# Performance work log

Measured on AMD Instinct MI355X. Metric: run time of the kernel, lower is better.

Reference implementation:

```python
import math
import jax, jax.numpy as jnp
from jax import lax

D_MODEL = 2048
BATCH = 4
SEQ = 2048
DEPTH = 2
DEC_BATCH = 128
DEC_SEQ = 8
PAST_LEN = 16384

N_MIXERS = 2
N_RET = (DEPTH + 1) // 2
N_GDN = DEPTH // 2
RET_HEADS = D_MODEL // 256
RET_DK = D_MODEL // RET_HEADS
RET_DV = 2 * D_MODEL // RET_HEADS
RET_QK = RET_HEADS * RET_DK
RET_V = RET_HEADS * RET_DV
RET_IN = 2 * RET_QK + 2 * RET_V
ROPE_BASE = 10000.0
GDN_DK = 128
GDN_DV = 128
GDN_K_HEADS = D_MODEL // 128
GDN_V_HEADS = 2 * GDN_K_HEADS
GDN_QK = GDN_K_HEADS * GDN_DK
GDN_V = GDN_V_HEADS * GDN_DV
GDN_CONV_CH = 2 * GDN_QK + GDN_V
GDN_IN = GDN_CONV_CH + GDN_V + 2 * GDN_V_HEADS
CONV_W = 4
D_FF = 5632
FFN_RES = 0.5
N_SUB = 3
CHUNK = 64
EPS = 1e-6


def rmsnorm(x, w=None):
    xf = x.astype(jnp.float32)
    y = xf * lax.rsqrt(jnp.mean(xf * xf, -1, keepdims=True) + EPS)
    if w is not None:
        y = y * w.astype(jnp.float32)
    return y.astype(x.dtype)


def l2norm(x):
    return x * lax.rsqrt(jnp.sum(x * x, -1, keepdims=True) + EPS)


def swiglu(h, w_gu, w_down):
    gate, up = jnp.split(h @ w_gu, 2, axis=-1)
    return (jax.nn.silu(gate) * up) @ w_down


def adaln_in(x, mod, j, w):
    return rmsnorm(x, w) * (1 + mod[:, j, 1]) + mod[:, j, 0]


def adaln_out(y, mod, j, w):
    return mod[:, j, 2] * rmsnorm(y, w)


def rotary(x, pos):
    half = x.shape[-1] // 2
    inv = 1.0 / (ROPE_BASE ** jnp.linspace(0.0, 1.0, half, dtype=jnp.float32))
    ang = pos.astype(jnp.float32)[:, None] * inv[None, :]
    cos = jnp.cos(ang)[None, :, None, :]
    sin = jnp.sin(ang)[None, :, None, :]
    x1, x2 = x[..., :half], x[..., half:]
    return jnp.concatenate([x1 * cos - x2 * sin, x1 * sin + x2 * cos], axis=-1)


def to_chunks(t, n, c):
    b, _, h = t.shape[:3]
    t = t.reshape((b, n, c, h) + t.shape[3:])
    perm = (1, 0, 3, 2) + tuple(range(4, t.ndim))
    return t.transpose(perm)


def from_chunks(t):
    n, b, h, c, d = t.shape
    return t.transpose(1, 0, 3, 2, 4).reshape(b, n * c, h, d)


def retention_chunked(q, k, v, s0):
    _, L, H, _ = q.shape
    C = math.gcd(CHUNK, L)
    N = L // C
    log_g = jnp.log1p(-jnp.exp2(-5.0 - jnp.arange(H, dtype=jnp.float32)))
    idx = jnp.arange(C, dtype=jnp.float32)
    diff = idx[:, None] - idx[None, :]
    causal = diff >= 0
    dmask = jnp.where(causal[None], jnp.exp(log_g[:, None, None] * jnp.where(causal, diff, 0.0)[None]), 0.0)
    q_decay = jnp.exp(log_g[:, None] * (idx[None, :] + 1.0))[None, :, :, None]
    k_decay = jnp.exp(log_g[:, None] * (C - 1.0 - idx)[None, :])[None, :, :, None]
    chunk_decay = jnp.exp(log_g * C)[None, :, None, None]

    def step(s, inp):
        qi, ki, vi = inp
        scores = jnp.einsum('bhid,bhjd->bhij', qi, ki) * dmask
        o = jnp.einsum('bhij,bhjv->bhiv', scores, vi) + jnp.einsum('bhid,bhdv->bhiv', qi, s) * q_decay
        s = s * chunk_decay + jnp.einsum('bhjd,bhjv->bhdv', ki * k_decay, vi)
        return s, o

    s_fin, out = lax.scan(step, s0, (to_chunks(q, N, C), to_chunks(k, N, C), to_chunks(v, N, C)))
    return from_chunks(out), s_fin


def retention_mixer(h, w_in, w_out, s0, pos0):
    B, L, _ = h.shape
    f32 = jnp.float32
    q, k, v, g = jnp.split(h @ w_in, [RET_QK, 2 * RET_QK, 2 * RET_QK + RET_V], axis=-1)
    pos = pos0 + jnp.arange(L)
    q = rotary(q.reshape(B, L, RET_HEADS, RET_DK).astype(f32), pos) * (RET_DK ** -0.5)
    k = rotary(k.reshape(B, L, RET_HEADS, RET_DK).astype(f32), pos)
    v = v.reshape(B, L, RET_HEADS, RET_DV).astype(f32)
    o, s = retention_chunked(q, k, v, s0.astype(f32))
    o = rmsnorm(o).reshape(B, L, RET_V)
    o = jax.nn.silu(g.astype(f32)) * o
    return o.astype(h.dtype) @ w_out, s.astype(s0.dtype)


def causal_conv(u, buf, w):
    L = u.shape[1]
    full = jnp.concatenate([buf.astype(u.dtype), u], axis=1)
    out = full[:, 0:L] * w[0]
    for j in range(1, CONV_W):
        out = out + full[:, j:j + L] * w[j]
    return jax.nn.silu(out), full[:, -(CONV_W - 1):]


def gated_delta_chunked(q, k, v, g, beta, s0):
    _, L, H, dk = q.shape
    dv = v.shape[-1]
    C = math.gcd(CHUNK, L)
    N = L // C
    qc, kc, vc = to_chunks(q, N, C), to_chunks(k, N, C), to_chunks(v, N, C)
    bc = to_chunks(beta, N, C)[..., None]
    gc = jnp.cumsum(to_chunks(g, N, C), axis=-1)
    tri = jnp.tril(jnp.ones((C, C), dtype=bool))
    strict = jnp.tril(jnp.ones((C, C), dtype=bool), -1)
    decay = jnp.exp(jnp.where(tri, gc[..., :, None] - gc[..., None, :], -jnp.inf))
    kb = kc * bc
    lmat = jnp.where(strict, jnp.einsum('nbhid,nbhjd->nbhij', kb, kc) * decay, 0.0)
    a_mat = lmat + jnp.eye(C, dtype=lmat.dtype)
    rhs = jnp.concatenate([vc * bc, kb * jnp.exp(gc)[..., None]], axis=-1)
    sol = lax.linalg.triangular_solve(a_mat, rhs, left_side=True, lower=True, unit_diagonal=True)
    uc, wc = sol[..., :dv], sol[..., dv:]
    attn = jnp.where(tri, jnp.einsum('nbhid,nbhjd->nbhij', qc, kc) * decay, 0.0)

    def step(s, inp):
        qi, ki, ui, wi, gi, ai = inp
        v_new = ui - jnp.einsum('bhcd,bhdv->bhcv', wi, s)
        o = jnp.einsum('bhcd,bhdv->bhcv', qi * jnp.exp(gi)[..., None], s) + jnp.einsum('bhij,bhjv->bhiv', ai, v_new)
        g_last = gi[..., -1:]
        s = s * jnp.exp(g_last)[..., None] + jnp.einsum('bhcd,bhcv->bhdv', ki * jnp.exp(g_last - gi)[..., None], v_new)
        return s, o

    s_fin, out = lax.scan(step, s0, (qc, kc, uc, wc, gc, attn))
    return from_chunks(out), s_fin


def gdn_mixer(h, w_in, conv_w, a_log, dt_bias, norm_w, w_out, s0, buf0):
    B, L, _ = h.shape
    f32 = jnp.float32
    qkv, z, a, b = jnp.split(h @ w_in, [GDN_CONV_CH, GDN_CONV_CH + GDN_V, GDN_CONV_CH + GDN_V + GDN_V_HEADS], axis=-1)
    qkv_c, buf = causal_conv(qkv, buf0, conv_w)
    q, k, v = jnp.split(qkv_c.astype(f32), [GDN_QK, 2 * GDN_QK], axis=-1)
    rep = GDN_V_HEADS // GDN_K_HEADS
    q = jnp.repeat(l2norm(q.reshape(B, L, GDN_K_HEADS, GDN_DK)), rep, axis=2) * (GDN_DK ** -0.5)
    k = jnp.repeat(l2norm(k.reshape(B, L, GDN_K_HEADS, GDN_DK)), rep, axis=2)
    v = v.reshape(B, L, GDN_V_HEADS, GDN_DV)
    g = -jnp.exp(a_log.astype(f32)) * jax.nn.softplus(a.astype(f32) + dt_bias.astype(f32))
    beta = jax.nn.sigmoid(b.astype(f32))
    o, s = gated_delta_chunked(q, k, v, g, beta, s0.astype(f32))
    o = rmsnorm(o, norm_w) * jax.nn.silu(z.reshape(B, L, GDN_V_HEADS, GDN_DV).astype(f32))
    return o.reshape(B, L, GDN_V).astype(h.dtype) @ w_out, s.astype(s0.dtype), buf.astype(buf0.dtype)


def trunk(x, c, pos0, ret_state, gdn_state, conv_state, w_ada, b_ada, norm_pre, norm_post,
          ffn_w_gu, ffn_w_down, ret_w_in, ret_w_out, gdn_w_in, gdn_conv_w, gdn_a_log,
          gdn_dt_bias, gdn_norm_w, gdn_w_out):
    B = x.shape[0]
    cs = jax.nn.silu(c)
    new_ret, new_gdn, new_conv = [], [], []
    for i in range(DEPTH):
        mod = (cs @ w_ada[i] + b_ada[i]).reshape(B, N_SUB, 3, 1, D_MODEL)
        h = adaln_in(x, mod, 0, norm_pre[i, 0])
        x = x + FFN_RES * adaln_out(swiglu(h, ffn_w_gu[i, 0], ffn_w_down[i, 0]), mod, 0, norm_post[i, 0])
        h = adaln_in(x, mod, 1, norm_pre[i, 1])
        r = i // N_MIXERS
        if i % N_MIXERS == 0:
            y, s = retention_mixer(h, ret_w_in[r], ret_w_out[r], ret_state[r], pos0)
            new_ret.append(s)
        else:
            y, s, buf = gdn_mixer(h, gdn_w_in[r], gdn_conv_w[r], gdn_a_log[r], gdn_dt_bias[r],
                                  gdn_norm_w[r], gdn_w_out[r], gdn_state[r], conv_state[r])
            new_gdn.append(s)
            new_conv.append(buf)
        x = x + adaln_out(y, mod, 1, norm_post[i, 1])
        h = adaln_in(x, mod, 2, norm_pre[i, 2])
        x = x + FFN_RES * adaln_out(swiglu(h, ffn_w_gu[i, 1], ffn_w_down[i, 1]), mod, 2, norm_post[i, 2])
    return x, jnp.stack(new_ret), jnp.stack(new_gdn), jnp.stack(new_conv)


def setup_inputs(seed: int = 0) -> dict:
    key = jax.random.key(seed)
    ks = jax.random.split(key, 24)
    f32 = jnp.float32
    nrm = lambda k, shape, s: jax.random.normal(k, shape, f32) * s
    dt = jnp.exp(jax.random.uniform(ks[20], (N_GDN, GDN_V_HEADS), f32, math.log(0.001), math.log(0.1)))
    return {
        'x_prompt': nrm(ks[0], (BATCH, SEQ, D_MODEL), 1.0),
        'x_sample': nrm(ks[1], (DEC_BATCH, DEC_SEQ, D_MODEL), 1.0),
        'c_prompt': nrm(ks[2], (BATCH, D_MODEL), 1.0),
        'c_sample': nrm(ks[3], (DEC_BATCH, D_MODEL), 1.0),
        'state_ret': nrm(ks[4], (N_RET, DEC_BATCH, RET_HEADS, RET_DK, RET_DV), 1.0),
        'state_gdn': nrm(ks[5], (N_GDN, DEC_BATCH, GDN_V_HEADS, GDN_DK, GDN_DV), 0.3),
        'state_conv': nrm(ks[6], (N_GDN, DEC_BATCH, CONV_W - 1, GDN_CONV_CH), 1.0),
        'w_ada': nrm(ks[7], (DEPTH, D_MODEL, N_SUB * 3 * D_MODEL), D_MODEL ** -0.5),
        'b_ada': nrm(ks[8], (DEPTH, N_SUB * 3 * D_MODEL), 0.02),
        'norm_pre': 1.0 + nrm(ks[9], (DEPTH, N_SUB, D_MODEL), 0.05),
        'norm_post': 1.0 + nrm(ks[10], (DEPTH, N_SUB, D_MODEL), 0.05),
        'ffn_w_gu': nrm(ks[11], (DEPTH, 2, D_MODEL, 2 * D_FF), D_MODEL ** -0.5),
        'ffn_w_down': nrm(ks[12], (DEPTH, 2, D_FF, D_MODEL), D_FF ** -0.5),
        'ret_w_in': nrm(ks[13], (N_RET, D_MODEL, RET_IN), D_MODEL ** -0.5),
        'ret_w_out': nrm(ks[14], (N_RET, RET_V, D_MODEL), RET_V ** -0.5),
        'gdn_w_in': nrm(ks[15], (N_GDN, D_MODEL, GDN_IN), D_MODEL ** -0.5),
        'gdn_conv_w': nrm(ks[16], (N_GDN, CONV_W, GDN_CONV_CH), CONV_W ** -0.5),
        'gdn_a_log': jnp.log(jax.random.uniform(ks[17], (N_GDN, GDN_V_HEADS), f32, 1.0, 16.0)),
        'gdn_dt_bias': dt + jnp.log(-jnp.expm1(-dt)),
        'gdn_norm_w': 1.0 + nrm(ks[18], (N_GDN, GDN_DV), 0.05),
        'gdn_w_out': nrm(ks[19], (N_GDN, GDN_V, D_MODEL), GDN_V ** -0.5),
    }


def reference(x_prompt, x_sample, c_prompt, c_sample, state_ret, state_gdn, state_conv,
              w_ada, b_ada, norm_pre, norm_post, ffn_w_gu, ffn_w_down, ret_w_in, ret_w_out,
              gdn_w_in, gdn_conv_w, gdn_a_log, gdn_dt_bias, gdn_norm_w, gdn_w_out):
    B = x_prompt.shape[0]
    dt = x_prompt.dtype
    ret0 = jnp.zeros((N_RET, B, RET_HEADS, RET_DK, RET_DV), dt)
    gdn0 = jnp.zeros((N_GDN, B, GDN_V_HEADS, GDN_DK, GDN_DV), dt)
    conv0 = jnp.zeros((N_GDN, B, CONV_W - 1, GDN_CONV_CH), dt)
    weights = (w_ada, b_ada, norm_pre, norm_post, ffn_w_gu, ffn_w_down, ret_w_in, ret_w_out,
               gdn_w_in, gdn_conv_w, gdn_a_log, gdn_dt_bias, gdn_norm_w, gdn_w_out)
# ... rest of the reference not shown
```

## Files before the change

kernel.hip:

```cpp
#include <hip/hip_runtime.h>
#include <cstdio>
#include <cstdint>
#define ONE_LAUNCH 1
#define PROBE_MASK 0x0u
namespace pg8 {
#define PG8_LAS __attribute__((address_space(3)))
typedef unsigned short bf16_t;
typedef short bf16x8 __attribute__((ext_vector_type(8)));
typedef float f32x4 __attribute__((ext_vector_type(4)));
typedef unsigned u32x4 __attribute__((ext_vector_type(4)));
constexpr int BM = 256, BK = 64, HALF = 128, HTB = HALF * BK * 2  , STAGE_BYTES = 8 * HTB, NXCD = 8, WGM = 8;

__host__ __device__ __forceinline__ int lds_byte(int r, int c) { const int st = (r >> 4) * 2 + (c >> 5), rr = r & 15, cc = c & 31, ob = rr * 64 + cc * 2; return st * 1024 + (ob ^ (((ob >> 9) & 1) << 5)); }
__host__ __device__ __forceinline__ void stage_rc(int b, int& R, int& C) { const int st = b / 1024, sb = b % 1024, swz = sb ^ (((sb >> 9) & 1) << 5); R = (st >> 1) * 16 + swz / 64; C = (st & 1) * 32 + (swz % 64) / 2; }
__host__ __device__ __forceinline__ int perm32(int rho) { const int n = rho >> 4, i = rho & 15; return 8 * (i >> 2) + 4 * n + (i & 3); }

struct Unit { int pm, pn, k0, nt, ks; };
struct Gemm { const bf16_t* A; const bf16_t* Bt; int M, N, K; };

struct StaticOrder {
    int nM, nN, nwg, G, c, ntf;
    __host__ __device__ void init(int M, int N, int K, int G_, int c_) { nM = M / BM; nN = N / BM; nwg = nM * nN; G = G_; c = c_; ntf = K / BK; }
    __host__ __device__ bool next(int i, Unit& u) const {
        const long L = (long)i * G + c; if (L >= nwg) return false;
// ... 44 lines not shown
                    *(u32x4*)(rowp + bj * HALF) = w; } }
        if (ab != nullptr && u.pn == abtile && wc < 2) {
#pragma unroll
            for (int ai = 0; ai < 2; ++ai)
#pragma unroll
                for (int m = 0; m < 4; ++m) { float* rp = ab + (size_t)(row0 + ai * HALF + m * 16) * 64 + wc * 32 + 8 * fq;
                    *(f32x4*)(rp) = acc[ai][0][m][0]; *(f32x4*)(rp + 4) = acc[ai][0][m][1]; }
        }
    }
};
struct EpiSwiGLU {
    static constexpr bool PERM = false, AFTER_DRAIN = false;
    bf16_t* O; int ldc;
    __device__ __forceinline__ void operator()(const f32x4 (&acc)[2][2][4][2], const Unit& u, int wr, int wc, int fr, int fq) const {
        const int row0 = u.pm * BM + wr * 64 + fr; const int col0 = u.pn * HALF + wc * 32 + 8 * fq;
#pragma unroll
        for (int ai = 0; ai < 2; ++ai)
#pragma unroll
            for (int m = 0; m < 4; ++m) { bf16_t* rowp = O + (size_t)(row0 + ai * HALF + m * 16) * ldc + col0; float r[8];
#pragma unroll
                for (int bj = 0; bj < 2; ++bj) { const f32x4 g = acc[ai][bj][m][0], up = acc[ai][bj][m][1];
#pragma unroll
                    for (int j = 0; j < 4; ++j) r[4 * bj + j] = g[j] * __builtin_amdgcn_rcpf(1.0f + __expf(-g[j])) * up[j]; }
                u32x4 w; w.x = cvt_pk_bf16(r[0], r[1]); w.y = cvt_pk_bf16(r[2], r[3]); w.z = cvt_pk_bf16(r[4], r[5]); w.w = cvt_pk_bf16(r[6], r[7]);
                *(u32x4*)rowp = w; }
    }
};
struct TailSplitOrder {
    StaticOrder S0; int q, P;
    __host__ __device__ void init(int N, int K, int G, int c) { S0.init(32 * BM, N, K, G, c); q = (c % NXCD) * (G / NXCD) + c / NXCD; P = K / 128; }
    __host__ __device__ bool next(int i, Unit& u) const {
        if (i == 0) return S0.next(0, u);
        if (i == 1) { const int x = q >> 5, l = q & 31, j = l & 7, t = l >> 3; u.pm = 32 + 2 * (x >> 2) + (t >> 1); u.pn = 2 * (x & 3) + (t & 1); const int p0 = (P * j) >> 3, p1 = (P * (j + 1)) >> 3; u.k0 = p0 * 128; u.nt = (p1 - p0) * 2; u.ks = j; return true; }
        return false;
    }
    __device__ __forceinline__ void a_ready(const Unit&) const {}
    __device__ __forceinline__ void done(const Unit&) const {}
};
struct EpiY {
    static constexpr bool PERM = true, AFTER_DRAIN = false;
    bf16_t* Y; int ldc; bf16_t* S; size_t slab_stride;
    __device__ __forceinline__ void operator()(const f32x4 (&acc)[2][2][4][2], const Unit& u, int wr, int wc, int fr, int fq) const {
        const int col0 = u.pn * BM + wc * 32 + 8 * fq; const bool tail = u.ks >= 0;
        bf16_t* base = tail ? S + (size_t)u.ks * slab_stride : Y;
        const int row0 = (tail ? u.pm - 32 : u.pm) * BM + wr * 64 + fr;
#pragma unroll
        for (int ai = 0; ai < 2; ++ai)
#pragma unroll
            for (int m = 0; m < 4; ++m) { bf16_t* rowp = base + (size_t)(row0 + ai * HALF + m * 16) * ldc + col0;
#pragma unroll
                for (int bj = 0; bj < 2; ++bj) { const f32x4 v0 = acc[ai][bj][m][0], v1 = acc[ai][bj][m][1];
                    u32x4 w; w.x = cvt_pk_bf16(v0[0], v0[1]); w.y = cvt_pk_bf16(v0[2], v0[3]); w.z = cvt_pk_bf16(v1[0], v1[1]); w.w = cvt_pk_bf16(v1[2], v1[3]);
                    *(u32x4*)(rowp + bj * HALF) = w; } }
    }
};
template <class Epi, class Sched, bool ALIGN_EPI = false, bool SP2 = false>
__device__ __forceinline__ void gemm_phase(PG8_LAS unsigned char* lds, const Gemm g, const Sched& S, const Epi& E) {
    const int tid = threadIdx.x, wid = __builtin_amdgcn_readfirstlane(tid >> 6), lane = tid & 63, wr = wid >> 2, wc = wid & 3, fr = lane & 15, fq = lane >> 4;
    const int K = g.K;
    unsigned voffA[2], voffB[2];
#pragma unroll
    for (int i = 0; i < 2; ++i) { int R, C; stage_rc(tid * 16 + i * 8192, R, C); const int Rb = Epi::PERM ? ((R & ~31) + perm32(R & 31)) : R;
        voffA[i] = (unsigned)(R * K + C) * 2u; voffB[i] = (unsigned)(Rb * K + C) * 2u; }
    const size_t kstep = (size_t)(BK * 2);
    const size_t hstep = (size_t)HALF * K * 2;
    const size_t tstep = 2 * hstep;
    const unsigned ldsw = (unsigned)wid * 1024u;
    const int aoff = lds_byte(wr * 64 + fr, fq * 8), boff = lds_byte(wc * 32 + fr, fq * 8);
#define PG8_SA(b, h) (((b) * 2 + (h)) * HTB)
#define PG8_SB(b, h) ((4 + (b) * 2 + (h)) * HTB)
#define PG8_STAGE(bufoff, gbase, voff) do { _Pragma("unroll") for (int _i = 0; _i < 2; ++_i) \
        __builtin_amdgcn_global_load_lds((const unsigned*)((const char*)(gbase) + (voff)[_i]), (PG8_LAS unsigned*)(lds + (bufoff) + ldsw + _i * 8192), 16, 0, 0); } while (0)
#define PG8_LDA(dst, b, h) do { _Pragma("unroll") for (int m = 0; m < 4; ++m) _Pragma("unroll") for (int k = 0; k < 2; ++k) dst[m][k] = *(const PG8_LAS bf16x8*)(lds + PG8_SA(b, h) + aoff + m * 2048 + k * 1024); } while (0)
#define PG8_LDB(dst, b, h) do { _Pragma("unroll") for (int n = 0; n < 2; ++n) _Pragma("unroll") for (int k = 0; k < 2; ++k) dst[n][k] = *(const PG8_LAS bf16x8*)(lds + PG8_SB(b, h) + boff + n * 2048 + k * 1024); } while (0)
#define PG8_MMA(ai, bj, At, Bt) do { __builtin_amdgcn_s_setprio(1); _Pragma("unroll") for (int m = 0; m < 4; ++m) _Pragma("unroll") for (int n = 0; n < 2; ++n) _Pragma("unroll") for (int k = 0; k < 2; ++k) \
        acc[ai][bj][m][n] = __builtin_amdgcn_mfma_f32_16x16x32_bf16(Bt[n][k], At[m][k], acc[ai][bj][m][n], 0, 0, 0); __builtin_amdgcn_s_setprio(0); } while (0)
#define PG8_WAIT_V(n) asm volatile("s_waitcnt vmcnt(" #n ")" ::: "memory")
#define PG8_WAIT_L(n) asm volatile("s_waitcnt lgkmcnt(" #n ")" ::: "memory")
#define PG8_BAR __builtin_amdgcn_s_barrier()
#define PG8_SCHED __builtin_amdgcn_sched_barrier(0)
    Unit cur, nxt; int ui = 0;
    if (!S.next(0, cur)) return;
    f32x4 acc[2][2][4][2];
#pragma unroll
    for (int a = 0; a < 2; ++a)
#pragma unroll
        for (int b = 0; b < 2; ++b)
#pragma unroll
            for (int m = 0; m < 4; ++m)
#pragma unroll
                for (int n = 0; n < 2; ++n) acc[a][b][m][n] = (f32x4){0.f, 0.f, 0.f, 0.f};
    bf16x8 At[4][2], B0[2][2], B1[2][2];
    const char* cA = (const char*)g.A + (size_t)cur.pm * tstep + (size_t)cur.k0 * 2; const char* cB = (const char*)g.Bt + (size_t)cur.pn * tstep + (size_t)cur.k0 * 2;
    S.a_ready(cur);
    if constexpr (SP2) {
        PG8_STAGE(PG8_SB(0, 0), cB, voffB); PG8_STAGE(PG8_SB(0, 1), cB + hstep, voffB); PG8_STAGE(PG8_SA(0, 0), cA, voffA); PG8_STAGE(PG8_SA(0, 1), cA + hstep, voffA);
        if (wr == 1) PG8_BAR;
        PG8_WAIT_V(2); PG8_BAR;
        PG8_STAGE(PG8_SB(1, 0), cB + kstep, voffB); PG8_STAGE(PG8_SA(1, 0), cA + kstep, voffA); PG8_STAGE(PG8_SB(1, 1), cB + hstep + kstep, voffB);
        PG8_WAIT_V(6); PG8_BAR;
    } else {
        PG8_STAGE(PG8_SB(0, 0), cB, voffB); PG8_STAGE(PG8_SA(0, 0), cA, voffA); PG8_STAGE(PG8_SB(0, 1), cB + hstep, voffB); PG8_STAGE(PG8_SA(0, 1), cA + hstep, voffA);
        if (wr == 1) PG8_BAR;
        PG8_WAIT_V(4); PG8_BAR;
        PG8_STAGE(PG8_SB(1, 0), cB + kstep, voffB); PG8_STAGE(PG8_SA(1, 0), cA + kstep, voffA); PG8_STAGE(PG8_SB(1, 1), cB + hstep + kstep, voffB);
        PG8_WAIT_V(6); PG8_BAR;
// ... 132 lines not shown
            asm volatile("s_waitcnt vmcnt(0)" ::: "memory");
        }
    }
    __syncthreads();
}


typedef unsigned short bf16;
typedef short bf16x8 __attribute__((ext_vector_type(8)));
typedef float f32x4 __attribute__((ext_vector_type(4)));
typedef float f32x2 __attribute__((ext_vector_type(2)));
typedef unsigned u32x4 __attribute__((ext_vector_type(4)));
typedef unsigned u32x2 __attribute__((ext_vector_type(2)));

constexpr int D = 2048, MP = 8192, MS = 1024, M = MP + MS, DFF = 5632, NGU = 2 * DFF;
constexpr int SEQ = 2048, NB = 4, DB = 128, DSEQ = 8, PAST = 16384;
constexpr int RIN = 12288, RV = 4096;
constexpr int GIN = 12352, GINP = 12544;
constexpr int NMOD = 36864, LMOD = 18432, MODROWS = 256, NMB = 132;
constexpr int CONVCH = 8192;
constexpr float EPS = 1e-6f;
constexpr int NPH = 25;

constexpr size_t O_Y = 0, O_RETP = (size_t)M * D, O_RETS = O_RETP + (size_t)NB * 8 * 256 * 512, O_GDNP = O_RETS + (size_t)DB * 8 * 256 * 512,
                 O_GDNS = O_GDNP + (size_t)NB * 32 * 128 * 128, O_CONVP = O_GDNS + (size_t)DB * 32 * 128 * 128, O_CONVS = O_CONVP + (size_t)NB * 3 * CONVCH,
                 O_END = O_CONVS + (size_t)DB * 3 * CONVCH;

constexpr size_t MiB = 1u << 20;
constexpr size_t al(size_t x) { return (x + MiB - 1) / MiB * MiB; }
constexpr size_t WS_CTL = 0, CTL_BYTES = MiB;
constexpr size_t WS_WADA = WS_CTL + CTL_BYTES;
constexpr size_t WS_WGU = WS_WADA + al((size_t)NMOD * D * 2);
constexpr size_t SZ_WGU = (size_t)NGU * D * 2;
constexpr size_t WS_WDN = WS_WGU + al(4 * SZ_WGU);
constexpr size_t SZ_WDN = (size_t)D * DFF * 2;
constexpr size_t WS_WRI = WS_WDN + al(4 * SZ_WDN);
constexpr size_t WS_WRO = WS_WRI + al((size_t)RIN * D * 2);
constexpr size_t WS_WGI = WS_WRO + al((size_t)D * RV * 2);
constexpr size_t WS_WGO = WS_WGI + al((size_t)GINP * D * 2);
constexpr size_t WS_CS = WS_WGO + al((size_t)D * RV * 2);
constexpr size_t WS_MOD = WS_CS + al((size_t)MODROWS * D * 2);
constexpr size_t WS_ROT = WS_MOD + al((size_t)MODROWS * NMOD * 4);
constexpr size_t WS_H = WS_ROT + al((size_t)2056 * 128 * 8);
constexpr size_t WS_P = WS_H + al((size_t)M * D * 2);
constexpr size_t WS_Y = WS_P + al((size_t)M * GINP * 2);
constexpr size_t WS_XB = WS_Y + al((size_t)M * D * 4);
constexpr size_t WS_YS = WS_XB + al((size_t)M * D * 2);
constexpr size_t WS_OB = WS_YS + al((size_t)8 * MS * D * 4);
constexpr size_t WS_AO = WS_OB + al((size_t)M * RV * 4);
constexpr size_t WS_AB = WS_AO + al((size_t)M * RV * 2);
constexpr size_t WS_GL = WS_AB + al((size_t)M * 64 * 4);
constexpr size_t WS_F1 = WS_GL + MiB;
constexpr size_t F1_ITEM = 73728, F1_QG = 0, F1_W = 16384, F1_UT = 32768, F1_KDT = 49152, F1_ATT = 65536;
constexpr size_t WS_END = WS_F1 + al(4096 * F1_ITEM);

constexpr int LDS_BYTES = 160 * 1024;
constexpr int MISC_OFF = LDS_BYTES - 256;

__device__ __forceinline__ unsigned pk2(float lo, float hi) { return pg8::cvt_pk_bf16(lo, hi); }
__device__ __forceinline__ bf16 f2bf(float f) { return (bf16)(pk2(f, 0.f) & 0xffffu); }
__device__ __forceinline__ float bflo(unsigned w) { return __uint_as_float(w << 16); }
__device__ __forceinline__ float bfhi(unsigned w) { return __uint_as_float(w & 0xffff0000u); }
__device__ __forceinline__ float bf2f(bf16 b) { return __uint_as_float(((unsigned)b) << 16); }
__device__ __forceinline__ void unpack8(const u32x4 w, float (&f)[8]) { f[0] = bflo(w.x); f[1] = bfhi(w.x); f[2] = bflo(w.y); f[3] = bfhi(w.y); f[4] = bflo(w.z); f[5] = bfhi(w.z); f[6] = bflo(w.w); f[7] = bfhi(w.w); }
__device__ __forceinline__ u32x4 pack8(const float (&f)[8]) { u32x4 w; w.x = pk2(f[0], f[1]); w.y = pk2(f[2], f[3]); w.z = pk2(f[4], f[5]); w.w = pk2(f[6], f[7]); return w; }
#define LDS_BARRIER() do { asm volatile("s_waitcnt lgkmcnt(0)" ::: "memory"); __builtin_amdgcn_s_barrier(); asm volatile("" ::: "memory"); } while (0)
__device__ __forceinline__ float wave_sum(float v) {
#pragma unroll
    for (int o = 1; o < 64; o <<= 1) v += __shfl_xor(v, o);
    return v;
}
__device__ __forceinline__ float silu_f(float x) { return x / (1.0f + __expf(-x)); }
__device__ __forceinline__ float silu_fast(float x) { return x * __builtin_amdgcn_rcpf(1.0f + __expf(-x)); }
__device__ __forceinline__ float sigmoid_f(float x) { return 1.0f / (1.0f + __expf(-x)); }
__device__ __forceinline__ float softplus_f(float x) { return fmaxf(x, 0.f) + log1pf(__expf(-fabsf(x))); }

template <int K>
__device__ __forceinline__ void mma_tile(f32x4& acc, const LAS bf16* X, int ldx, const LAS bf16* Y, int ldy, int lane) {
    const int r = lane & 15, kq = lane >> 4;
    const LAS bf16* xp = X + r * ldx + kq * 8;
    const LAS bf16* yp = Y + r * ldy + kq * 8;
#pragma unroll
    for (int k = 0; k < K; k += 32) {
        const bf16x8 a = *(const LAS bf16x8*)(xp + k);
        const bf16x8 b = *(const LAS bf16x8*)(yp + k);
        acc = __builtin_amdgcn_mfma_f32_16x16x32_bf16(a, b, acc, 0, 0, 0);
    }
}

typedef short s16x4 __attribute__((ext_vector_type(4)));
__device__ __forceinline__ bf16x8 frag_tr(const LAS bf16* Mk, int ld, int lane) {
    const int g = lane >> 4, t = lane & 15, q = t >> 2, p = t & 3;
    const LAS bf16* a = Mk + (8 * g + q) * ld + 4 * p;
    const s16x4 lo = __builtin_amdgcn_ds_read_tr16_b64_v4i16((LAS s16x4*)a);
    const s16x4 hi = __builtin_amdgcn_ds_read_tr16_b64_v4i16((LAS s16x4*)(a + 4 * ld));
    return (bf16x8){lo[0], lo[1], lo[2], lo[3], hi[0], hi[1], hi[2], hi[3]};
}
__device__ __forceinline__ bf16x8 frag_n(const LAS bf16* T, int ld, int k0, int lane) { return *(const LAS bf16x8*)(T + (lane & 15) * ld + (lane >> 4) * 8 + k0); }
#define MFMA16(a, b, c) __builtin_amdgcn_mfma_f32_16x16x32_bf16((a), (b), (c), 0, 0, 0)
template <int K, bool XT, bool YT>
__device__ __forceinline__ void mma_tile2(f32x4& acc, const LAS bf16* X, int ldx, const LAS bf16* Y, int ldy, int lane) {
    const int r = lane & 15, kq = lane >> 4;
#pragma unroll
    for (int k = 0; k < K; k += 32) {
        const bf16x8 a = XT ? frag_tr(X + k * ldx, ldx, lane) : *(const LAS bf16x8*)(X + r * ldx + kq * 8 + k);
        const bf16x8 b = YT ? frag_tr(Y + k * ldy, ldy, lane) : *(const LAS bf16x8*)(Y + r * ldy + kq * 8 + k);
        acc = __builtin_amdgcn_mfma_f32_16x16x32_bf16(a, b, acc, 0, 0, 0);
// ... 695 lines not shown
            for (int i = 0; i < 8; ++i) f[3 + i] = bf2f(P[(size_t)(rbase + i) * GINP + ch]);
#pragma unroll
            for (int tap = 0; tap < 4; ++tap) w[tap] = convw[tap * CONVCH + ch];
#pragma unroll
            for (int tok = 0; tok < 8; ++tok) wl[2048 + tok * 128 + 2 * lane + c] = silu_fast(f[tok] * w[0] + f[tok + 1] * w[1] + f[tok + 2] * w[2] + f[tok + 3] * w[3]); }
        asm volatile("" ::: "memory");
        f32x2 S[64];
        { const float* sp = S0 + (size_t)item * 16384 + half * 64;
#pragma unroll
          for (int d = 0; d < 64; ++d) S[d] = *(const f32x2*)(sp + d * 128 + loff); }
#pragma unroll
        for (int tok = 0; tok < 8; ++tok) {
            const LAS f32x4* qp = (const LAS f32x4*)(wl + tok * 256 + 64 * hh); const LAS f32x4* kp = (const LAS f32x4*)(wl + tok * 256 + 128 + 64 * hh);
            f32x2 kS = (f32x2){0.f, 0.f}, qS = (f32x2){0.f, 0.f}, kS1 = (f32x2){0.f, 0.f}, qS1 = (f32x2){0.f, 0.f};
#pragma unroll
            for (int j = 0; j < 16; ++j) { const f32x4 k4 = kp[j], q4 = qp[j];
                kS += k4[0] * S[4 * j] + k4[2] * S[4 * j + 2]; kS1 += k4[1] * S[4 * j + 1] + k4[3] * S[4 * j + 3];
                qS += q4[0] * S[4 * j] + q4[2] * S[4 * j + 2]; qS1 += q4[1] * S[4 * j + 1] + q4[3] * S[4 * j + 3];
                if ((j & 3) == 3) asm volatile("" ::: "memory"); }
            kS += kS1; qS += qS1;
            kS[0] += __shfl_xor(kS[0], 32); kS[1] += __shfl_xor(kS[1], 32); qS[0] += __shfl_xor(qS[0], 32); qS[1] += __shfl_xor(qS[1], 32);
            asm volatile("" ::: "memory");
            const float a = __shfl(a_l, tok), bt = __shfl(b_l, tok);
            const f32x2 vtk = *(const LAS f32x2*)(wl + 2048 + tok * 128 + 2 * lane);
            const f32x2 dv = bt * (vtk - a * kS);
            if (hh == 0) *(LAS f32x2*)(wl + 3072 + tok * 128 + half * 64 + 2 * cp) = a * qS + kq[tok] * dv;
#pragma unroll
            for (int j = 0; j < 16; ++j) { const f32x4 k4 = kp[j];
                S[4 * j] = a * S[4 * j] + k4[0] * dv; S[4 * j + 1] = a * S[4 * j + 1] + k4[1] * dv; S[4 * j + 2] = a * S[4 * j + 2] + k4[2] * dv; S[4 * j + 3] = a * S[4 * j + 3] + k4[3] * dv;
                if ((j & 7) == 7) asm volatile("" ::: "memory"); }
        }
        { float* dp = gdns + (size_t)item * 16384 + half * 64;
#pragma unroll
          for (int d = 0; d < 64; ++d) *(f32x2*)(dp + d * 128 + loff) = S[d]; }
    }
    { const f32x2 nw = *(const f32x2*)(normw + 2 * lane);
#pragma unroll
      for (int tok = 0; tok < 8; ++tok) { const f32x2 ov = *(const LAS f32x2*)(wl + 3072 + tok * 128 + 2 * lane);
          const float ss = wave_sum(ov[0] * ov[0] + ov[1] * ov[1]); const float rstd = 1.0f / sqrtf(ss * (1.0f / 128.0f) + EPS);
          const unsigned zw = *(const unsigned*)(P + (size_t)(rbase + tok) * GINP + 8192 + hv * 128 + 2 * lane);
          *(unsigned*)(AO + (size_t)(rbase + tok) * RV + hv * 128 + 2 * lane) = pk2(ov[0] * rstd * nw[0] * silu_fast(bflo(zw)), ov[1] * rstd * nw[1] * silu_fast(bfhi(zw))); } }
}

#ifndef ONE_LAUNCH
#define ONE_LAUNCH 1
#endif

template <class Epi>
__device__ __forceinline__ void run_gemm(LAS unsigned char* lds, const bf16* A, const bf16* Bt, int m, int n, int k, const Epi& E) {
    pg8::Gemm g{A, Bt, m, n, k}; pg8::StaticOrder S; S.init(m, n, k, (int)gridDim.x, (int)blockIdx.x);
    pg8::gemm_phase<Epi, pg8::StaticOrder, true, true>(lds, g, S, E);
}

__device__ __forceinline__ void run_gemm_n2048(LAS unsigned char* lds, const bf16* A, const bf16* Bt, int k, bf16* Y, bf16* YS) {
    pg8::Gemm g{A, Bt, M, D, k};
    if (gridDim.x == 256) { pg8::TailSplitOrder S; S.init(D, k, 256, (int)blockIdx.x); pg8::gemm_phase<pg8::EpiY, pg8::TailSplitOrder, true, true>(lds, g, S, pg8::EpiY{Y, D, YS, (size_t)MS * D}); }
    else { pg8::StaticOrder S; S.init(M, D, k, (int)gridDim.x, (int)blockIdx.x); pg8::gemm_phase<pg8::EpiY, pg8::StaticOrder, true, true>(lds, g, S, pg8::EpiY{Y, D, YS, (size_t)MS * D}); }
}

__global__ void __launch_bounds__(512, 2) fwd_kernel(Args a) {
    extern __shared__ __attribute__((aligned(16))) unsigned char lds_raw[];
    LAS unsigned char* lds = (LAS unsigned char*)lds_raw;
    const int tid = threadIdx.x, lane = tid & 63, wave = __builtin_amdgcn_readfirstlane(tid >> 6);
    const int lo = a.ph_lo, hi = a.ph_hi;
#if ONE_LAUNCH
    volatile LAS unsigned* MISC = (volatile LAS unsigned*)(lds + MISC_OFF);
    if (tid < 4) MISC[tid] = 0u;
    __syncthreads();
    XcdBarrier bar = xcd_barrier_post((unsigned*)(a.ws + WS_CTL) + (size_t)a.li * 4096, MISC);
#define SEAMB() xcd_barrier(bar)
#else
#define SEAMB() do { } while (0)
#endif
#define IN(k) (lo <= (k) && (k) < hi)
#ifndef PROBE_F1
#define PROBE_F1 1
#endif
#ifndef PROBE_GS
#define PROBE_GS 1
#endif
#ifndef PROBE_MASK
#define PROBE_MASK 0u
#endif
#ifndef PROBE_XBAR
#define PROBE_XBAR 0
#endif
#define PH(k, ...) if (IN(k)) { __VA_ARGS__ if ((k) + 1 < hi) SEAMB(); if ((k) == 2) for (int xb_ = 0; xb_ < PROBE_XBAR; ++xb_) SEAMB(); }

#define xp (a.in[0])
#define xs (a.in[1])
#define npre (a.in[9])
#define npost (a.in[10])
#define Hb ((bf16*)(a.ws + WS_H))
#define Pb ((bf16*)(a.ws + WS_P))
#define AOb ((bf16*)(a.ws + WS_AO))
#define Yb ((bf16*)(a.ws + WS_Y))
#define XBb ((bf16*)(a.ws + WS_XB))
#define YSb ((bf16*)(a.ws + WS_YS))
#define YSsel (gridDim.x == 256 ? YSb : (bf16*)nullptr)
#define OBb ((bf16*)(a.ws + WS_OB))
#define MODb ((float*)(a.ws + WS_MOD))
#define ABb ((float*)(a.ws + WS_AB))
#define GLb ((float*)(a.ws + WS_GL))
#define ROTb ((const f32x2*)(a.ws + WS_ROT))

    PH(0,  prep_phase(a, lds, tid, lane, wave);)

    PH(2,  thin_phase<true, false, true, false>(xp, xs, XBb, a.out, Yb, YSsel, MODb, npost, 0, 0.f, npre + 0 * D, 0 * LMOD + 0 * 6144, Hb, lds, tid, lane, wave);)
    PH(3,  run_gemm(lds, Hb, (const bf16*)(a.ws + WS_WGU + 0 * SZ_WGU), M, NGU, D, pg8::EpiSwiGLU{Pb, DFF});)
    PH(4,  run_gemm_n2048(lds, Pb, (const bf16*)(a.ws + WS_WDN + 0 * SZ_WDN), DFF, Yb, YSb);)
    PH(5,  thin_phase<true, true, true, false>(xp, xs, XBb, a.out, Yb, YSsel, MODb, npost + 0 * D, 0 * LMOD + 0 * 6144 + 4096, 0.5f, npre + 1 * D, 0 * LMOD + 1 * 6144, Hb, lds, tid, lane, wave);)
    PH(6,  run_gemm(lds, Hb, (const bf16*)(a.ws + WS_WRI), M, RIN, D, pg8::EpiBf16G{Pb, RIN, nullptr, -1});)
    PH(7,
        for (int it = blockIdx.x; it < 256; it += gridDim.x) ret_prompt_item(it, Pb, ROTb, OBb, a.out + O_RETP, lds, tid, lane, wave);
        for (int it = blockIdx.x; it < DB * 8; it += gridDim.x) ret_sample_item(it, Pb, ROTb, a.in[4], OBb, a.out + O_RETS, lds, tid, lane, wave);)
    PH(8,  ret_norm_phase(OBb, Pb, AOb, lane, wave);)
    PH(9,  run_gemm_n2048(lds, AOb, (const bf16*)(a.ws + WS_WRO), RV, Yb, YSb);)
    PH(10,  thin_phase<false, true, true, false>(xp, xs, XBb, a.out, Yb, YSsel, MODb, npost + 1 * D, 0 * LMOD + 1 * 6144 + 4096, 1.0f, npre + 2 * D, 0 * LMOD + 2 * 6144, Hb, lds, tid, lane, wave);)
    PH(11,  run_gemm(lds, Hb, (const bf16*)(a.ws + WS_WGU + 1 * SZ_WGU), M, NGU, D, pg8::EpiSwiGLU{Pb, DFF});)
    PH(12,  run_gemm_n2048(lds, Pb, (const bf16*)(a.ws + WS_WDN + 1 * SZ_WDN), DFF, Yb, YSb);)
    PH(13,  thin_phase<false, true, true, false>(xp, xs, XBb, a.out, Yb, YSsel, MODb, npost + 2 * D, 0 * LMOD + 2 * 6144 + 4096, 0.5f, npre + 3 * D, 1 * LMOD + 0 * 6144, Hb, lds, tid, lane, wave);)

    PH(14,  run_gemm(lds, Hb, (const bf16*)(a.ws + WS_WGU + 2 * SZ_WGU), M, NGU, D, pg8::EpiSwiGLU{Pb, DFF});)
    PH(15,  run_gemm_n2048(lds, Pb, (const bf16*)(a.ws + WS_WDN + 2 * SZ_WDN), DFF, Yb, YSb);)
    PH(16,  thin_phase<false, true, true, false>(xp, xs, XBb, a.out, Yb, YSsel, MODb, npost + 3 * D, 1 * LMOD + 0 * 6144 + 4096, 0.5f, npre + 4 * D, 1 * LMOD + 1 * 6144, Hb, lds, tid, lane, wave);)
    PH(17,  run_gemm(lds, Hb, (const bf16*)(a.ws + WS_WGI), M, GINP, D, pg8::EpiBf16G{Pb, GINP, ABb, 48});)
    PH(18,
        gdn_f1_block(Pb, ABb, a.in[16], a.in[17], a.in[18], a.ws + WS_F1, GLb, lds, tid, lane, wave);
        { const int gt = (int)blockIdx.x * 512 + tid, GT = (int)gridDim.x * 512;
          for (int i = gt; i < (NB + DB) * 3 * (CONVCH / 8); i += GT) { const int c8 = (i % (CONVCH / 8)) * 8, j = (i / (CONVCH / 8)) % 3, bb = i / (3 * (CONVCH / 8));
              const int row = bb < NB ? bb * SEQ + SEQ - 3 + j : MP + (bb - NB) * DSEQ + DSEQ - 3 + j;
              float v[8]; unpack8(*(const u32x4*)(Pb + (size_t)row * GINP + c8), v);
              float* op = a.out + O_CONVP + (size_t)(bb * 3 + j) * CONVCH + c8; *(f32x4*)op = (f32x4){v[0], v[1], v[2], v[3]}; *(f32x4*)(op + 4) = (f32x4){v[4], v[5], v[6], v[7]}; } })
    PH(19,  if (blockIdx.x < 128) gdn_f2_item((int)blockIdx.x, a.ws + WS_F1, GLb, Pb, a.in[19], AOb, a.out + O_GDNP, lds, tid, lane, wave);
            else { LAS float* wl = (LAS float*)(lds + wave * 16384);
                   for (int item = ((int)blockIdx.x - 128) * 8 + wave; item < 4096; item += 1024)
                       gdn_sample_wave(item, Pb, ABb, a.in[16], a.in[17], a.in[18], a.in[19], a.in[5], a.in[6], AOb, a.out + O_GDNS, wl, lane); })
    PH(20,  run_gemm_n2048(lds, AOb, (const bf16*)(a.ws + WS_WGO), RV, Yb, YSb);)
    PH(21,  thin_phase<false, true, true, false>(xp, xs, XBb, a.out, Yb, YSsel, MODb, npost + 4 * D, 1 * LMOD + 1 * 6144 + 4096, 1.0f, npre + 5 * D, 1 * LMOD + 2 * 6144, Hb, lds, tid, lane, wave);)
    PH(22,  run_gemm(lds, Hb, (const bf16*)(a.ws + WS_WGU + 3 * SZ_WGU), M, NGU, D, pg8::EpiSwiGLU{Pb, DFF});)
    PH(23,  run_gemm_n2048(lds, Pb, (const bf16*)(a.ws + WS_WDN + 3 * SZ_WDN), DFF, Yb, YSb);)
    PH(24, thin_phase<false, true, false, true>(xp, xs, XBb, a.out, Yb, YSsel, MODb, npost + 5 * D, 1 * LMOD + 2 * 6144 + 4096, 0.5f, npre, 0, Hb, lds, tid, lane, wave);)
#undef IN
#undef SEAMB
#undef PH
#undef xp
#undef xs
#undef npre
#undef npost
#undef Hb
#undef Pb
#undef AOb
#undef Yb
#undef XBb
#undef YSb
#undef YSsel
#undef OBb
#undef MODb
#undef ABb
#undef GLb
#undef ROTb
}

extern "C" void kernel_launch(void* const* d_in, const int* in_sizes, int n_in, void* d_out, int out_size, void* d_ws, size_t ws_size, hipStream_t stream) {
    static int grid = 0;
    if (grid == 0) {
        if (n_in != 21 || (size_t)out_size != O_END || ws_size < WS_END) { fprintf(stderr, "kernel_launch: unexpected problem: n_in %d out %d ws %zu (need %zu)\n", n_in, out_size, ws_size, (size_t)WS_END); grid = -1; return; }
        int dev = 0, cus = 0, per_cu = 0;
        if (hipGetDevice(&dev) != hipSuccess || hipDeviceGetAttribute(&cus, hipDeviceAttributeMultiprocessorCount, dev) != hipSuccess) { grid = -1; return; }
        if (hipFuncSetAttribute((const void*)fwd_kernel, hipFuncAttributeMaxDynamicSharedMemorySize, LDS_BYTES) != hipSuccess) { fprintf(stderr, "kernel_launch: hipFuncSetAttribute failed\n"); grid = -1; return; }
        if (hipOccupancyMaxActiveBlocksPerMultiprocessor(&per_cu, (const void*)fwd_kernel, 512, LDS_BYTES) != hipSuccess || per_cu < 1) { fprintf(stderr, "kernel_launch: occupancy query says %d blocks per CU\n", per_cu); }
        (void)hipGetLastError();
        if (cus < 256) { fprintf(stderr, "kernel_launch: built for a 256-CU device, found %d\n", cus); grid = -1; return; }
        grid = 256;
    }
    if (grid < 0) return;
    (void)hipMemsetAsync((char*)d_ws + WS_CTL, 0, CTL_BYTES, stream);
    Args a{};
    for (int i = 0; i < 21; ++i) a.in[i] = (const float*)d_in[i];
    a.out = (float*)d_out; a.ws = (unsigned char*)d_ws;
#if ONE_LAUNCH
    int lo = 0;
    for (int k = 0; k < NPH; ++k) if ((PROBE_MASK >> k) & 1u) { a.ph_lo = lo; a.ph_hi = k + 1; hipLaunchKernelGGL(fwd_kernel, dim3(grid), dim3(512), LDS_BYTES, stream, a); lo = k; ++a.li; }
    a.ph_lo = lo; a.ph_hi = NPH;
    hipLaunchKernelGGL(fwd_kernel, dim3(grid), dim3(512), LDS_BYTES, stream, a);
#else
    for (int k = 0; k < NPH; ++k) { a.ph_lo = k; a.ph_hi = k + 1; hipLaunchKernelGGL(fwd_kernel, dim3(grid), dim3(512), LDS_BYTES, stream, a); }
#endif
    const hipError_t le = hipPeekAtLastError();
    if (le != hipSuccess) fprintf(stderr, "kernel_launch: launch failed: %s\n", hipGetErrorName(le));
}
```

Measured before the change: 4.640 ms.

## Split-K the tail wave of gate/up GEMMs with a SwiGLU fixup pass

The gate/up FFN GEMMs now use a custom schedule. Blocks run six full output tiles each, then the remaining 48 tiles are split five ways along K across 240 blocks, which writes partial gate/up sums to a new workspace slab. A fixup loop sums the five partials, applies SiLU*up and writes the activation, followed by a grid barrier before the down-projection. This targets the idle final wave of tiles, at the cost of extra partial-sum traffic, an added grid-wide sync, and bf16 rounding of the partials. The schedule hardcodes a grid of 256.

```diff
diff --git a/kernel.hip b/kernel.hip
--- a/kernel.hip
+++ b/kernel.hip
@@ -120,6 +120,47 @@
                 for (int bj = 0; bj < 2; ++bj) { const f32x4 v0 = acc[ai][bj][m][0], v1 = acc[ai][bj][m][1];
                     u32x4 w; w.x = cvt_pk_bf16(v0[0], v0[1]); w.y = cvt_pk_bf16(v0[2], v0[3]); w.z = cvt_pk_bf16(v1[0], v1[1]); w.w = cvt_pk_bf16(v1[2], v1[3]);
                     *(u32x4*)(rowp + bj * HALF) = w; } }
+    }
+};
+
+struct GuSplitOrder {
+    StaticOrder S0; int c;
+    __host__ __device__ void init(int M, int N, int K, int G, int c_) { S0.init(M, N, K, G, c_); c = c_; }
+    __host__ __device__ bool next(int i, Unit& u) const {
+        if (i < 6) return S0.next(i, u);
+        if (i == 6 && c < 240) { StaticOrder T = S0; T.c = c / 5; if (!T.next(6, u)) return false; const int j = c % 5, p0 = (16 * j) / 5, p1 = (16 * (j + 1)) / 5; u.k0 = p0 * 128; u.nt = (p1 - p0) * 2; u.ks = j; return true; }
+        return false;
+    }
+    __device__ __forceinline__ void a_ready(const Unit&) const {}
+    __device__ __forceinline__ void done(const Unit&) const {}
+};
+struct EpiSwiGLUSplit {
+    static constexpr bool PERM = false, AFTER_DRAIN = false;
+    bf16_t* O; int ldc; bf16_t* SL;
+    __device__ __forceinline__ void operator()(const f32x4 (&acc)[2][2][4][2], const Unit& u, int wr, int wc, int fr, int fq) const {
+        if (u.ks < 0) {
+            const int row0 = u.pm * BM + wr * 64 + fr; const int col0 = u.pn * HALF + wc * 32 + 8 * fq;
+#pragma unroll
+            for (int ai = 0; ai < 2; ++ai)
+#pragma unroll
+                for (int m = 0; m < 4; ++m) { bf16_t* rowp = O + (size_t)(row0 + ai * HALF + m * 16) * ldc + col0; float r[8];
+#pragma unroll
+                    for (int bj = 0; bj < 2; ++bj) { const f32x4 g = acc[ai][bj][m][0], up = acc[ai][bj][m][1];
+#pragma unroll
+                        for (int j = 0; j < 4; ++j) r[4 * bj + j] = g[j] * __builtin_amdgcn_rcpf(1.0f + __expf(-g[j])) * up[j]; }
+                    u32x4 w; w.x = cvt_pk_bf16(r[0], r[1]); w.y = cvt_pk_bf16(r[2], r[3]); w.z = cvt_pk_bf16(r[4], r[5]); w.w = cvt_pk_bf16(r[6], r[7]);
+                    *(u32x4*)rowp = w; }
+        } else {
+            bf16_t* gp = SL + ((size_t)((int)blockIdx.x / 5) * 5 + u.ks) * (2 * 256 * 128); bf16_t* up_ = gp + 256 * 128;
+            const int col0 = wc * 32 + 8 * fq;
+#pragma unroll
+            for (int ai = 0; ai < 2; ++ai)
+#pragma unroll
+                for (int m = 0; m < 4; ++m) { const int rl = ai * HALF + wr * 64 + m * 16 + fr;
+                    const f32x4 g0 = acc[ai][0][m][0], g1 = acc[ai][1][m][0], u0 = acc[ai][0][m][1], u1 = acc[ai][1][m][1];
+                    u32x4 w; w.x = cvt_pk_bf16(g0[0], g0[1]); w.y = cvt_pk_bf16(g0[2], g0[3]); w.z = cvt_pk_bf16(g1[0], g1[1]); w.w = cvt_pk_bf16(g1[2], g1[3]); *(u32x4*)(gp + rl * 128 + col0) = w;
+                    w.x = cvt_pk_bf16(u0[0], u0[1]); w.y = cvt_pk_bf16(u0[2], u0[3]); w.z = cvt_pk_bf16(u1[0], u1[1]); w.w = cvt_pk_bf16(u1[2], u1[3]); *(u32x4*)(up_ + rl * 128 + col0) = w; }
+        }
     }
 };
 template <class Epi, class Sched, bool ALIGN_EPI = false, bool SP2 = false>
@@ -358,7 +399,8 @@
 constexpr size_t WS_GL = WS_AB + al((size_t)M * 64 * 4);
 constexpr size_t WS_F1 = WS_GL + MiB;
 constexpr size_t F1_ITEM = 73728, F1_QG = 0, F1_W = 16384, F1_UT = 32768, F1_KDT = 49152, F1_ATT = 65536;
-constexpr size_t WS_END = WS_F1 + al(4096 * F1_ITEM);
+constexpr size_t WS_GS = WS_F1 + al(4096 * F1_ITEM);
+constexpr size_t WS_END = WS_GS + al((size_t)240 * 2 * 256 * 128 * 2);
 
 constexpr int LDS_BYTES = 160 * 1024;
 constexpr int MISC_OFF = LDS_BYTES - 256;
@@ -1160,6 +1202,26 @@
     pg8::gemm_phase<Epi, pg8::StaticOrder, true, true>(lds, g, S, E);
 }
 
+__device__ __forceinline__ void run_gemm_gu(LAS unsigned char* lds, const bf16* A, const bf16* Bt, bf16* ACT, bf16* SL) {
+    pg8::Gemm g{A, Bt, M, NGU, D}; pg8::GuSplitOrder S; S.init(M, NGU, D, 256, (int)blockIdx.x);
+    pg8::gemm_phase<pg8::EpiSwiGLUSplit, pg8::GuSplitOrder, true, true>(lds, g, S, pg8::EpiSwiGLUSplit{ACT, DFF, SL});
+}
+__device__ __forceinline__ void gu_fixup(bf16* ACT, const bf16* SL, int tid) {
+    for (int task = (int)blockIdx.x * 512 + tid; task < 48 * 256 * 16; task += 256 * 512) { const int t = task >> 12, row = (task >> 4) & 255, g8 = (task & 15) * 8;
+        pg8::StaticOrder S; S.init(M, NGU, D, 256, t); pg8::Unit u; S.next(6, u);
+        const bf16* gp = SL + (size_t)t * 5 * (2 * 256 * 128) + row * 128 + g8;
+        float gs[8], us[8];
+#pragma unroll
+        for (int e = 0; e < 8; ++e) { gs[e] = 0.f; us[e] = 0.f; }
+#pragma unroll
+        for (int j = 0; j < 5; ++j) { float a[8], b2[8]; unpack8(*(const u32x4*)(gp + (size_t)j * (2 * 256 * 128)), a); unpack8(*(const u32x4*)(gp + (size_t)j * (2 * 256 * 128) + 256 * 128), b2);
+#pragma unroll
+            for (int e = 0; e < 8; ++e) { gs[e] += a[e]; us[e] += b2[e]; } }
+        float r[8];
+#pragma unroll
+        for (int e = 0; e < 8; ++e) r[e] = silu_fast(gs[e]) * us[e];
+        *(u32x4*)(ACT + (size_t)(u.pm * 256 + row) * DFF + u.pn * 128 + g8) = pack8(r); }
+}
 __device__ __forceinline__ void run_gemm_n2048(LAS unsigned char* lds, const bf16* A, const bf16* Bt, int k, bf16* Y, bf16* YS) {
     pg8::Gemm g{A, Bt, M, D, k};
     if (gridDim.x == 256) { pg8::TailSplitOrder S; S.init(D, k, 256, (int)blockIdx.x); pg8::gemm_phase<pg8::EpiY, pg8::TailSplitOrder, true, true>(lds, g, S, pg8::EpiY{Y, D, YS, (size_t)MS * D}); }
@@ -1215,8 +1277,8 @@
     PH(0,  prep_phase(a, lds, tid, lane, wave);)
 
     PH(2,  thin_phase<true, false, true, false>(xp, xs, XBb, a.out, Yb, YSsel, MODb, npost, 0, 0.f, npre + 0 * D, 0 * LMOD + 0 * 6144, Hb, lds, tid, lane, wave);)
-    PH(3,  run_gemm(lds, Hb, (const bf16*)(a.ws + WS_WGU + 0 * SZ_WGU), M, NGU, D, pg8::EpiSwiGLU{Pb, DFF});)
-    PH(4,  run_gemm_n2048(lds, Pb, (const bf16*)(a.ws + WS_WDN + 0 * SZ_WDN), DFF, Yb, YSb);)
+    PH(3,  run_gemm_gu(lds, Hb, (const bf16*)(a.ws + WS_WGU + 0 * SZ_WGU), Pb, (bf16*)(a.ws + WS_GS));)
+    PH(4,  gu_fixup(Pb, (const bf16*)(a.ws + WS_GS), tid); SEAMB(); run_gemm_n2048(lds, Pb, (const bf16*)(a.ws + WS_WDN + 0 * SZ_WDN), DFF, Yb, YSb);)
     PH(5,  thin_phase<true, true, true, false>(xp, xs, XBb, a.out, Yb, YSsel, MODb, npost + 0 * D, 0 * LMOD + 0 * 6144 + 4096, 0.5f, npre + 1 * D, 0 * LMOD + 1 * 6144, Hb, lds, tid, lane, wave);)
     PH(6,  run_gemm(lds, Hb, (const bf16*)(a.ws + WS_WRI), M, RIN, D, pg8::EpiBf16G{Pb, RIN, nullptr, -1});)
     PH(7,
@@ -1225,12 +1287,12 @@
     PH(8,  ret_norm_phase(OBb, Pb, AOb, lane, wave);)
     PH(9,  run_gemm_n2048(lds, AOb, (const bf16*)(a.ws + WS_WRO), RV, Yb, YSb);)
     PH(10,  thin_phase<false, true, true, false>(xp, xs, XBb, a.out, Yb, YSsel, MODb, npost + 1 * D, 0 * LMOD + 1 * 6144 + 4096, 1.0f, npre + 2 * D, 0 * LMOD + 2 * 6144, Hb, lds, tid, lane, wave);)
-    PH(11,  run_gemm(lds, Hb, (const bf16*)(a.ws + WS_WGU + 1 * SZ_WGU), M, NGU, D, pg8::EpiSwiGLU{Pb, DFF});)
-    PH(12,  run_gemm_n2048(lds, Pb, (const bf16*)(a.ws + WS_WDN + 1 * SZ_WDN), DFF, Yb, YSb);)
+    PH(11,  run_gemm_gu(lds, Hb, (const bf16*)(a.ws + WS_WGU + 1 * SZ_WGU), Pb, (bf16*)(a.ws + WS_GS));)
+    PH(12,  gu_fixup(Pb, (const bf16*)(a.ws + WS_GS), tid); SEAMB(); run_gemm_n2048(lds, Pb, (const bf16*)(a.ws + WS_WDN + 1 * SZ_WDN), DFF, Yb, YSb);)
     PH(13,  thin_phase<false, true, true, false>(xp, xs, XBb, a.out, Yb, YSsel, MODb, npost + 2 * D, 0 * LMOD + 2 * 6144 + 4096, 0.5f, npre + 3 * D, 1 * LMOD + 0 * 6144, Hb, lds, tid, lane, wave);)
 
-    PH(14,  run_gemm(lds, Hb, (const bf16*)(a.ws + WS_WGU + 2 * SZ_WGU), M, NGU, D, pg8::EpiSwiGLU{Pb, DFF});)
-    PH(15,  run_gemm_n2048(lds, Pb, (const bf16*)(a.ws + WS_WDN + 2 * SZ_WDN), DFF, Yb, YSb);)
+    PH(14,  run_gemm_gu(lds, Hb, (const bf16*)(a.ws + WS_WGU + 2 * SZ_WGU), Pb, (bf16*)(a.ws + WS_GS));)
+    PH(15,  gu_fixup(Pb, (const bf16*)(a.ws + WS_GS), tid); SEAMB(); run_gemm_n2048(lds, Pb, (const bf16*)(a.ws + WS_WDN + 2 * SZ_WDN), DFF, Yb, YSb);)
     PH(16,  thin_phase<false, true, true, false>(xp, xs, XBb, a.out, Yb, YSsel, MODb, npost + 3 * D, 1 * LMOD + 0 * 6144 + 4096, 0.5f, npre + 4 * D, 1 * LMOD + 1 * 6144, Hb, lds, tid, lane, wave);)
     PH(17,  run_gemm(lds, Hb, (const bf16*)(a.ws + WS_WGI), M, GINP, D, pg8::EpiBf16G{Pb, GINP, ABb, 48});)
     PH(18,
@@ -1246,8 +1308,8 @@
                        gdn_sample_wave(item, Pb, ABb, a.in[16], a.in[17], a.in[18], a.in[19], a.in[5], a.in[6], AOb, a.out + O_GDNS, wl, lane); })
     PH(20,  run_gemm_n2048(lds, AOb, (const bf16*)(a.ws + WS_WGO), RV, Yb, YSb);)
     PH(21,  thin_phase<false, true, true, false>(xp, xs, XBb, a.out, Yb, YSsel, MODb, npost + 4 * D, 1 * LMOD + 1 * 6144 + 4096, 1.0f, npre + 5 * D, 1 * LMOD + 2 * 6144, Hb, lds, tid, lane, wave);)
-    PH(22,  run_gemm(lds, Hb, (const bf16*)(a.ws + WS_WGU + 3 * SZ_WGU), M, NGU, D, pg8::EpiSwiGLU{Pb, DFF});)
-    PH(23,  run_gemm_n2048(lds, Pb, (const bf16*)(a.ws + WS_WDN + 3 * SZ_WDN), DFF, Yb, YSb);)
+    PH(22,  run_gemm_gu(lds, Hb, (const bf16*)(a.ws + WS_WGU + 3 * SZ_WGU), Pb, (bf16*)(a.ws + WS_GS));)
+    PH(23,  gu_fixup(Pb, (const bf16*)(a.ws + WS_GS), tid); SEAMB(); run_gemm_n2048(lds, Pb, (const bf16*)(a.ws + WS_WDN + 3 * SZ_WDN), DFF, Yb, YSb);)
     PH(24, thin_phase<false, true, false, true>(xp, xs, XBb, a.out, Yb, YSsel, MODb, npost + 5 * D, 1 * LMOD + 2 * 6144 + 4096, 0.5f, npre, 0, Hb, lds, tid, lane, wave);)
 #undef IN
 #undef SEAMB
```

Measured after the change: 4.615 ms. About the same (-0.5%).
